# Optimization experiments

Hardware: AMD Instinct MI355X
Metric: run time of the kernel (lower is better)

## Reference

```python
"""Two-layer hybrid decoder trunk (YOCO-style dual path).

Layer 0 (self-decoder half): pre-RMSNorm -> one combined projection producing
q | k | v | per-head forget logits | SiLU gate -> QK-norm -> causal forgetting
attention (FoX: softmax logits plus cumulative log forget-gate bias, no rotary),
swept in 128-query blocks -> output * silu(gate) -> output projection -> residual.

Shared K/V: RMSNorm of the residual stream after the last A layer, one K/V
projection (4 KV heads), key QK-norm and partial rotary, computed once.

Layer 1 (cross-decoder half): pre-RMSNorm -> one combined projection producing
q | SiLU gate -> QK-norm, partial rotary (first 16 of 64 dims, theta 5e5) ->
sliding-window (128) grouped-query attention over the shared K/V with learned
per-head attention sinks, in banded 128-blocks -> output * silu(gate) ->
output projection -> residual.

Inputs: x (BATCH, SEQ, D_MODEL) float32, positions (SEQ,) int32, plus weights.
Output: (BATCH, SEQ, D_MODEL).
"""
import jax, jax.numpy as jnp
from jax import lax

D_MODEL = 1024
BATCH = 8
SEQ = 2048
DEPTH = 2

HEAD_DIM = 64
N_HEADS_A = D_MODEL // HEAD_DIM
WIDTH_A = N_HEADS_A * HEAD_DIM
N_Q_HEADS_B = D_MODEL // HEAD_DIM
N_KV_HEADS_B = 4
WIDTH_B = N_Q_HEADS_B * HEAD_DIM
KV_WIDTH_B = N_KV_HEADS_B * HEAD_DIM
WINDOW = 128
Q_BLOCK = 128
ROT_DIM = HEAD_DIM // 4
ROPE_THETA = 500000.0
EPS = 1e-6
N_A_LAYERS = DEPTH // 2
N_B_LAYERS = DEPTH - N_A_LAYERS


def rmsnorm(x, g):
    xf = x.astype(jnp.float32)
    y = xf * lax.rsqrt(jnp.mean(xf * xf, axis=-1, keepdims=True) + EPS)
    return (y * g.astype(jnp.float32)).astype(x.dtype)


def partial_rope(x, positions):
    x_rot, x_pass = x[..., :ROT_DIM], x[..., ROT_DIM:]
    half = ROT_DIM // 2
    inv_freq = jnp.power(jnp.float32(ROPE_THETA), -jnp.arange(0, ROT_DIM, 2, dtype=jnp.float32) / ROT_DIM)
    ang = positions.astype(jnp.float32)[:, None] * inv_freq[None, :]
    cos = jnp.cos(ang)[None, :, None, :]
    sin = jnp.sin(ang)[None, :, None, :]
    xr = x_rot.astype(jnp.float32)
    x1, x2 = xr[..., :half], xr[..., half:]
    rot = jnp.concatenate([x1 * cos - x2 * sin, x1 * sin + x2 * cos], axis=-1)
    return jnp.concatenate([rot.astype(x.dtype), x_pass], axis=-1)


def fox_attention(q, k, v, log_f):
    b, s, h, d = q.shape
    nb = s // Q_BLOCK
    scale = HEAD_DIM ** -0.5
    c = jnp.cumsum(log_f, axis=1)
    c_k = jnp.transpose(c, (0, 2, 1))
    q_blocks = jnp.moveaxis(q.reshape(b, nb, Q_BLOCK, h, d), 1, 0)
    c_blocks = jnp.moveaxis(c_k.reshape(b, h, nb, Q_BLOCK), 2, 0)
    k_pos = jnp.arange(s)

    def block(args):
        idx, qi, ci = args
        logits = jnp.einsum('bqhd,bkhd->bhqk', qi, k, preferred_element_type=jnp.float32) * scale
        logits = logits + ci[..., :, None] - c_k[..., None, :]
        q_pos = idx * Q_BLOCK + jnp.arange(Q_BLOCK)
        causal = k_pos[None, :] <= q_pos[:, None]
        logits = jnp.where(causal, logits, -jnp.inf)
        p = jax.nn.softmax(logits, axis=-1)
        return jnp.einsum('bhqk,bkhd->bqhd', p.astype(v.dtype), v)

    out = lax.map(block, (jnp.arange(nb), q_blocks, c_blocks))
    return jnp.moveaxis(out, 0, 1).reshape(b, s, h, d)


def swa_sink_attention(q, k, v, sinks):
    b, s, hq, d = q.shape
    hkv = k.shape[2]
    g = hq // hkv
    nb = s // WINDOW
    scale = HEAD_DIM ** -0.5
    qb = q.reshape(b, nb, WINDOW, hkv, g, d)
    pad = ((0, 0), (WINDOW, 0), (0, 0), (0, 0))
    kb = jnp.pad(k, pad).reshape(b, nb + 1, WINDOW, hkv, d)
    vb = jnp.pad(v, pad).reshape(b, nb + 1, WINDOW, hkv, d)
    k_band = jnp.concatenate([kb[:, :-1], kb[:, 1:]], axis=2)
    v_band = jnp.concatenate([vb[:, :-1], vb[:, 1:]], axis=2)
    logits = jnp.einsum('bnqhgd,bnkhd->bnhgqk', qb, k_band, preferred_element_type=jnp.float32) * scale
    diff = (jnp.arange(WINDOW)[:, None] + WINDOW) - jnp.arange(2 * WINDOW)[None, :]
    in_window = (diff >= 0) & (diff < WINDOW)
    k_abs = jnp.arange(nb)[:, None] * WINDOW + jnp.arange(2 * WINDOW)[None, :] - WINDOW
    valid = in_window[None] & (k_abs >= 0)[:, None, :]
    logits = jnp.where(valid[None, :, None, None], logits, -jnp.inf)
    sink = jnp.broadcast_to(sinks.astype(jnp.float32).reshape(1, 1, hkv, g, 1, 1), logits.shape[:-1] + (1,))
    probs = jax.nn.softmax(jnp.concatenate([logits, sink], axis=-1), axis=-1)[..., :-1]
    out = jnp.einsum('bnhgqk,bnkhd->bnqhgd', probs.astype(v.dtype), v_band)
    return out.reshape(b, s, hq, d)


def setup_inputs(seed: int = 0) -> dict:
    key = jax.random.key(seed)
    ks = jax.random.split(key, 20)
    f32 = jnp.float32
    in_a = 3 * WIDTH_A + N_HEADS_A + WIDTH_A
    in_b = WIDTH_B + WIDTH_B
    return {
        "x": jax.random.normal(ks[0], (BATCH, SEQ, D_MODEL), f32),
        "positions": jnp.arange(SEQ, dtype=jnp.int32),
        "norm_a_g": 1.0 + 0.02 * jax.random.normal(ks[1], (N_A_LAYERS, D_MODEL), f32),
        "w_in_a": jax.random.normal(ks[2], (N_A_LAYERS, D_MODEL, in_a), f32) * D_MODEL ** -0.5,
        "b_forget": 3.0 + 0.1 * jax.random.normal(ks[3], (N_A_LAYERS, N_HEADS_A), f32),
        "qnorm_a_g": 1.0 + 0.02 * jax.random.normal(ks[4], (N_A_LAYERS, HEAD_DIM), f32),
        "knorm_a_g": 1.0 + 0.02 * jax.random.normal(ks[5], (N_A_LAYERS, HEAD_DIM), f32),
        "w_out_a": jax.random.normal(ks[6], (N_A_LAYERS, WIDTH_A, D_MODEL), f32) * WIDTH_A ** -0.5,
        "kv_norm_g": 1.0 + 0.02 * jax.random.normal(ks[7], (D_MODEL,), f32),
        "w_kv": jax.random.normal(ks[8], (D_MODEL, 2 * KV_WIDTH_B), f32) * D_MODEL ** -0.5,
        "knorm_b_g": 1.0 + 0.02 * jax.random.normal(ks[9], (HEAD_DIM,), f32),
        "norm_b_g": 1.0 + 0.02 * jax.random.normal(ks[10], (N_B_LAYERS, D_MODEL), f32),
        "w_in_b": jax.random.normal(ks[11], (N_B_LAYERS, D_MODEL, in_b), f32) * D_MODEL ** -0.5,
        "qnorm_b_g": 1.0 + 0.02 * jax.random.normal(ks[12], (N_B_LAYERS, HEAD_DIM), f32),
        "sinks": 0.5 * jax.random.normal(ks[13], (N_B_LAYERS, N_Q_HEADS_B), f32),
        "w_out_b": jax.random.normal(ks[14], (N_B_LAYERS, WIDTH_B, D_MODEL), f32) * WIDTH_B ** -0.5,
    }


def reference(x, positions, norm_a_g, w_in_a, b_forget, qnorm_a_g, knorm_a_g, w_out_a,
              kv_norm_g, w_kv, knorm_b_g, norm_b_g, w_in_b, qnorm_b_g, sinks, w_out_b):
    b, s, _ = x.shape
    h = x
    k_shared = None
    v_shared = None
    for layer in range(DEPTH):
        if layer < N_A_LAYERS:
            i = layer
            u = rmsnorm(h, norm_a_g[i])
            proj = u @ w_in_a[i]
            q, k, v, f_logit, gate = jnp.split(
                proj, [WIDTH_A, 2 * WIDTH_A, 3 * WIDTH_A, 3 * WIDTH_A + N_HEADS_A], axis=-1)
            q = rmsnorm(q.reshape(b, s, N_HEADS_A, HEAD_DIM), qnorm_a_g[i])
            k = rmsnorm(k.reshape(b, s, N_HEADS_A, HEAD_DIM), knorm_a_g[i])
            v = v.reshape(b, s, N_HEADS_A, HEAD_DIM)
            log_f = jax.nn.log_sigmoid((f_logit + b_forget[i]).astype(jnp.float32))
            o = fox_attention(q, k, v, log_f).reshape(b, s, WIDTH_A)
            h = h + (o * jax.nn.silu(gate)) @ w_out_a[i]
        else:
            if layer == N_A_LAYERS:
                u_kv = rmsnorm(h, kv_norm_g)
                k_s, v_s = jnp.split(u_kv @ w_kv, [KV_WIDTH_B], axis=-1)
                k_shared = partial_rope(rmsnorm(k_s.reshape(b, s, N_KV_HEADS_B, HEAD_DIM), knorm_b_g), positions)
                v_shared = v_s.reshape(b, s, N_KV_HEADS_B, HEAD_DIM)
            j = layer - N_A_LAYERS
            u = rmsnorm(h, norm_b_g[j])
            q, gate = jnp.split(u @ w_in_b[j], [WIDTH_B], axis=-1)
            q = partial_rope(rmsnorm(q.reshape(b, s, N_Q_HEADS_B, HEAD_DIM), qnorm_b_g[j]), positions)
            o = swa_sink_attention(q, k_shared, v_shared, sinks[j]).reshape(b, s, WIDTH_B)
            h = h + (o * jax.nn.silu(gate)) @ w_out_b[j]
    return h
```

## Files before the change

kernel.hip:

```cpp
#define MK_CUTS 0
#define NAIVE_MASK 0
#include <hip/hip_runtime.h>
#include <stdint.h>
#include <cstdio>
#include <cmath>

typedef unsigned short bf16_t;
typedef short bf16x8 __attribute__((ext_vector_type(8)));
typedef float f32x4 __attribute__((ext_vector_type(4)));

constexpr int BATCH = 8, SEQ = 2048, DM = 1024, NH = 16, HD = 64, M = BATCH * SEQ;
constexpr int KVW = 256;
constexpr int NA = 4096;
constexpr int NB = 2560;
constexpr int WINA = 4112;
constexpr float EPS = 1e-6f;
constexpr float LOG2E = 1.4426950408889634f;
constexpr float C2 = 0.125f * LOG2E;

constexpr size_t MiB = 1u << 20;
constexpr size_t WS_CTL = 0;
constexpr size_t WS_WTA = 2 * MiB;
constexpr size_t WS_WTOA = 10 * MiB;
constexpr size_t WS_WTB = 12 * MiB;
// ... 340 lines not shown
#pragma unroll
                for (int m = 0; m < 4; ++m) { const int r = row0 + ai * HALF + m * 16;
#pragma unroll
                    for (int bj = 0; bj < 2; ++bj) { f32x4 y0 = acc[ai][bj][m][0], y1 = acc[ai][bj][m][1];
                        if (kind == 3) {
#pragma unroll
                            for (int i = 0; i < 4; ++i) { y0[i] = silu1(y0[i]); y1[i] = silu1(y1[i]); } }
                        u32x4 w; w.x = cvtpk(y0[0], y0[1]); w.y = cvtpk(y0[2], y0[3]); w.z = cvtpk(y1[0], y1[1]); w.w = cvtpk(y1[2], y1[3]);
                        *(u32x4*)(dcol + (size_t)r * pitch + bj * HALF) = w; } }
        }
    }
};

struct EpiRes1 {
    static constexpr bool PERM = false, AFTER_DRAIN = true;
    const float* x; float* out; bf16_t* hb; float* ss1;
    __device__ __forceinline__ void fused(f32x4 (&acc)[2][2][4][2], const Unit& u, int wr, int wc, int fr, int fq, PG8_LAS unsigned char* lds, int wid, int lane) const {
        PG8_LAS float* Pp = (PG8_LAS float*)lds;
        const int col0 = u.pn * BM + wc * 32 + 4 * fq;
#pragma unroll
        for (int ai = 0; ai < 2; ++ai)
#pragma unroll
            for (int m = 0; m < 4; ++m) { const int rl = ai * HALF + wr * 64 + m * 16 + fr; const size_t off = (size_t)(u.pm * BM + rl) * 1024 + col0; float ss = 0.f;
#pragma unroll
                for (int bj = 0; bj < 2; ++bj)
#pragma unroll
                    for (int n = 0; n < 2; ++n) { const f32x4 h = *(const f32x4*)(x + off + bj * HALF + n * 16) + acc[ai][bj][m][n];
                        *(f32x4*)(out + off + bj * HALF + n * 16) = h; ss += (h[0] * h[0] + h[1] * h[1]) + (h[2] * h[2] + h[3] * h[3]);
                        unsigned w0 = cvtpk(h[0], h[1]), w1 = cvtpk(h[2], h[3]); *(unsigned long long*)(hb + off + bj * HALF + n * 16) = (unsigned long long)w0 | ((unsigned long long)w1 << 32); }
                ss += __shfl_xor(ss, 16); ss += __shfl_xor(ss, 32);
                if (fq == 0) Pp[rl * 4 + wc] = ss;
                if (m & 1) asm volatile("" ::: "memory"); }
        asm volatile("s_waitcnt lgkmcnt(0)" ::: "memory"); __builtin_amdgcn_s_barrier(); asm volatile("" ::: "memory");
        const int t = wid * 64 + lane;
        if (t < 256) { const f32x4 pp = *(const PG8_LAS f32x4*)(Pp + t * 4); ss1[(size_t)(u.pm * BM + t) * 4 + u.pn] = (pp[0] + pp[1]) + (pp[2] + pp[3]); }
    }
};
struct EpiRes2 {
    static constexpr bool PERM = false, AFTER_DRAIN = true;
    float* out;
    __device__ __forceinline__ void fused(f32x4 (&acc)[2][2][4][2], const Unit& u, int wr, int wc, int fr, int fq, PG8_LAS unsigned char* lds, int wid, int lane) const {
        const int col0 = u.pn * BM + wc * 32 + 4 * fq;
#pragma unroll
        for (int ai = 0; ai < 2; ++ai)
#pragma unroll
            for (int m = 0; m < 4; ++m) { const size_t off = (size_t)(u.pm * BM + ai * HALF + wr * 64 + m * 16 + fr) * 1024 + col0;
#pragma unroll
                for (int bj = 0; bj < 2; ++bj)
#pragma unroll
                    for (int n = 0; n < 2; ++n) { float* o = out + off + bj * HALF + n * 16; *(f32x4*)o = *(const f32x4*)o + acc[ai][bj][m][n]; }
// ... 162 lines not shown
  for (int d0 = 0; d0 < 2; ++d0) { s16x4 lo[4], hi[4];
    #pragma unroll
    for (int ks = 0; ks < 4; ++ks) {
      asm volatile("ds_read_b64_tr_b16 %0,%1 offset:%c2" : "=&v"(lo[ks]) : "v"(vb), "i"(d0 * 4096 + ks * 1024) : "memory");
      asm volatile("ds_read_b64_tr_b16 %0,%1 offset:%c2" : "=&v"(hi[ks]) : "v"(vb), "i"(d0 * 4096 + ks * 1024 + 512) : "memory"); }
    asm volatile("s_waitcnt lgkmcnt(0)" ::: "memory"); SBAR();
    #define PK(k) (bf16x8){lo[k][0], lo[k][1], lo[k][2], lo[k][3], hi[k][0], hi[k][1], hi[k][2], hi[k][3]}
    o[d0] = __builtin_amdgcn_mfma_f32_32x32x16_bf16(pa0, PK(0), o[d0], 0, 0, 0);
    o[d0] = __builtin_amdgcn_mfma_f32_32x32x16_bf16(pa1, PK(1), o[d0], 0, 0, 0);
    o[d0] = __builtin_amdgcn_mfma_f32_32x32x16_bf16(pa2, PK(2), o[d0], 0, 0, 0);
    o[d0] = __builtin_amdgcn_mfma_f32_32x32x16_bf16(pa3, PK(3), o[d0], 0, 0, 0);
    #undef PK
  }
}

struct AUnit { int b, kvh, hq, q0, T0; };
template <int MODE> __device__ __forceinline__ void attn_unit(const AUnit u, const AUnit un, bool has_prev, bool has_next, bf16x8 (&qr)[4], const bf16* Q, const bf16* __restrict__ K, const bf16* __restrict__ V, const bf16* __restrict__ G, bf16* O, const float* ckb, const float* sinks, char* shm) {
  constexpr int KP = MODE ? 256 : 1024;
  constexpr int QROWS = MODE ? 128 : 256;
  int tid_ = threadIdx.x; asm volatile("" : "+v"(tid_));
  const int tid = tid_, lane = tid & 63, r32 = lane & 31, hi = lane >> 5; const int wid = __builtin_amdgcn_readfirstlane(tid >> 6);
  const int hw = MODE ? u.hq + (wid >> 2) : u.hq, rw = MODE ? 32 * (wid & 3) : 32 * wid;
  const long rowbase = (long)u.b * SEQ; const int q0 = u.q0, T0 = u.T0;
  const int NT = (q0 + QROWS) / KVBLK - T0;
  const bf16* Kh = K + (rowbase + (long)T0 * KVBLK) * KP + u.kvh * D, *Vh = V + (rowbase + (long)T0 * KVBLK) * KP + u.kvh * D;
  const unsigned lds0 = (unsigned)(uintptr_t)shm;
  const lds_cptr shm3 = (lds_cptr)shm;
  const unsigned koff = (unsigned)(lane * KP + wid * 8) * 2u;
  const unsigned voff = (unsigned)((16 * (wid & 3) + (lane >> 2)) * KP + (wid >> 2) * 32 + (lane & 3) * 8) * 2u;
  const unsigned kdst = lds0 + LDS_K + wid * 1024, vdst = lds0 + LDS_V + wid * 1024;
  #define DMA_K(t, slot) glds16(Kh + (long)(t) * KVBLK * KP, koff, (unsigned)__builtin_amdgcn_readfirstlane(kdst + (slot)))
  #define DMA_V(t, slot) glds16(Vh + (long)(t) * KVBLK * KP, voff, (unsigned)__builtin_amdgcn_readfirstlane(vdst + (slot)))
  const int vb0 = (int)(lds0 + LDS_V) + ((lane >> 4) & 1) * 32 + (lane & 3) * 8 + (4 * hi + ((lane & 15) >> 2)) * 64;
  bf16x8 kf[8];
  const lds_cptr kp0 = shm3 + LDS_K + hi * 1024 + r32 * 16; const lds_cptr vp0 = shm3 + LDS_V + ((lane >> 4) & 1) * 32 + (lane & 3) * 8 + (4 * hi + ((lane & 15) >> 2)) * 64;
  const __attribute__((address_space(3))) f32x4* bup = (const __attribute__((address_space(3))) f32x4*)(shm3 + LDS_BU) + hi;
  if (!has_prev) {
    DMA_K(0, 0); DMA_V(0, 0); DMA_K(1, SLOTB);
    const bf16* Qw = Q + (rowbase + q0 + rw) * DM + hw * D;
    #pragma unroll
    for (int d0 = 0; d0 < 4; ++d0) qr[d0] = *reinterpret_cast<const bf16x8*>(&Qw[(long)r32 * DM + d0 * 16 + hi * 8]);
    if (MODE == 0) {
      const float* ck = ckb + (size_t)(u.b * 16 + u.hq) * SEQ;
      const int nk = q0 + QROWS; const float cref = __hip_atomic_load((float*)ck + (nk - 1), __ATOMIC_RELAXED, __HIP_MEMORY_SCOPE_AGENT);
      const int k0 = tid * 4;
      if (k0 < nk) { const f32x4 c = *(const f32x4*)(ck + k0); *(f32x4*)((float*)(shm + LDS_BU) + k0) = (f32x4){cref, cref, cref, cref} - c; }
    }
    DMA_K(2, 2 * SLOTB);
  }
  float l_reg = 0.f; f32x16 o[2]; o[0] = f32x16{}; o[1] = f32x16{};
  const int dq = rw + r32 - (T0 * KVBLK - q0) - 4 * hi;
  #define CMASK(P0, P1, t) do { if (MODE == 1 || (t) >= NT - 4) amask<MODE>(P0, P1, dq - 64 * (t)); } while (0)
  #define MFMA32(a, b, c) __builtin_amdgcn_mfma_f32_32x32x16_bf16(a, b, c, 0, 0, 0)
  #define CI(X) (MODE ? f32x16{} : (X))
  #define BLD(P, base, j0) do { if (MODE == 0) { const f32x4 u_ = bup[(base) + 2 * (j0)], v_ = bup[(base) + 2 * (j0) + 2]; \
      P[4 * (j0)] = u_[0]; P[4 * (j0) + 1] = u_[1]; P[4 * (j0) + 2] = u_[2]; P[4 * (j0) + 3] = u_[3]; P[4 * (j0) + 4] = v_[0]; P[4 * (j0) + 5] = v_[1]; P[4 * (j0) + 6] = v_[2]; P[4 * (j0) + 7] = v_[3]; } } while (0)
  f32x16 pA0, pA1, pB0, pB1;
  int sl_prev = 0, sl_cur = 0, sl_next = SLOTB;
  #define ROT() do { sl_prev = sl_cur; sl_cur = sl_next; sl_next = (sl_next == (NSLOT - 1) * SLOTB) ? 0 : sl_next + SLOTB; } while (0)
  WAIT_BAR(3);
  if (MODE == 0) { BLD(pA0, 0, 0); BLD(pA0, 0, 2); BLD(pA1, 8, 0); BLD(pA1, 8, 2); }
  { const char* kb = shm + LDS_K + hi * 1024 + r32 * 16;
    #pragma unroll
    for (int d0 = 0; d0 < 4; ++d0) {
// ... 51 lines not shown
    STEP(pB0, pB1, pA0, pA1, t, true, true, true);     WAIT_BAR(2); ROT();
    STEP(pA0, pA1, pB0, pB1, t + 1, true, true, true); WAIT_BAR(2); ROT();
  }
  #undef CMASK
  #define CMASK(P0, P1, t) do { if (MODE == 1 || (t) >= NT - 4) amask<MODE>(P0, P1, dq - 64 * (t)); } while (0)
  #define ENDW(tt) do { if ((tt) + 3 < NT) { WAIT_BAR(2); } else if ((tt) + 2 < NT) { WAIT_BAR(1); } else { WAIT_BAR(0); } } while (0)
  for (; t + 1 < NT; t += 2) {
    STEP(pB0, pB1, pA0, pA1, t, (t + 3 < NT), (t + 1 < NT), (t + 1 < NT));         ENDW(t);     ROT();
    STEP(pA0, pA1, pB0, pB1, t + 1, (t + 4 < NT), (t + 2 < NT), (t + 2 < NT));     ENDW(t + 1); ROT();
  }
  STEP(pB0, pB1, pA0, pA1, NT - 1, false, false, false);
  u32x4 gv[4];
  { const bf16* Gw0 = G + (rowbase + q0 + rw) * DM + hw * D;
    #pragma unroll
    for (int i = 0; i < 4; ++i) gv[i] = *(const u32x4*)(Gw0 + (long)(i * 8 + (lane >> 3)) * DM + (lane & 7) * 8); }
  f32x4 cn = {}; float crefn = 0.f; const int k0n = tid * 4, nkn = un.q0 + QROWS;
  if (has_next) {
    const int hwn = MODE ? un.hq + (wid >> 2) : un.hq;
    const bf16* Qn = Q + ((long)un.b * SEQ + un.q0 + rw) * DM + hwn * D;
    #pragma unroll
    for (int d0 = 0; d0 < 4; ++d0) qr[d0] = *reinterpret_cast<const bf16x8*>(&Qn[(long)r32 * DM + d0 * 16 + hi * 8]);
    if (MODE == 0) { const float* ckn = ckb + (size_t)(un.b * 16 + un.hq) * SEQ; crefn = __hip_atomic_load((float*)ckn + (nkn - 1), __ATOMIC_RELAXED, __HIP_MEMORY_SCOPE_AGENT); if (k0n < nkn) cn = *(const f32x4*)(ckn + k0n); }
  }
  { float sacc = pB0[0] + pB0[1]; _Pragma("unroll") for (int r = 2; r < 16; ++r) sacc += pB0[r]; _Pragma("unroll") for (int r = 0; r < 16; ++r) sacc += pB1[r]; l_reg += sacc;
    pw0 = (u32x4){PKW(pB0, 0), PKW(pB0, 2), PKW(pB0, 4), PKW(pB0, 6)}; pw1 = (u32x4){PKW(pB0, 8), PKW(pB0, 10), PKW(pB0, 12), PKW(pB0, 14)}; pw2 = (u32x4){PKW(pB1, 0), PKW(pB1, 2), PKW(pB1, 4), PKW(pB1, 6)}; pw3 = (u32x4){PKW(pB1, 8), PKW(pB1, 10), PKW(pB1, 12), PKW(pB1, 14)};
    SBAR(); pv(o, vb0 + sl_cur, PAF(0), PAF(1), PAF(2), PAF(3)); }
  asm volatile("s_waitcnt lgkmcnt(0)\n\ts_barrier" ::: "memory");
  if (has_next) {
    if (MODE == 0) { if (k0n < nkn) *(f32x4*)((float*)(shm + LDS_BU) + k0n) = (f32x4){crefn, crefn, crefn, crefn} - cn; }
    const bf16* Khn = K + ((long)un.b * SEQ + (long)un.T0 * KVBLK) * KP + un.kvh * D, *Vhn = V + ((long)un.b * SEQ + (long)un.T0 * KVBLK) * KP + un.kvh * D;
    glds16(Khn, koff, (unsigned)__builtin_amdgcn_readfirstlane(kdst)); glds16(Vhn, voff, (unsigned)__builtin_amdgcn_readfirstlane(vdst));
    glds16(Khn + (long)KVBLK * KP, koff, (unsigned)__builtin_amdgcn_readfirstlane(kdst + SLOTB)); glds16(Khn + 2L * KVBLK * KP, koff, (unsigned)__builtin_amdgcn_readfirstlane(kdst + 2 * SLOTB));
  }
  #undef PKW
  #undef PAF
  #undef VFR
  #undef PIN
  #undef GAPA
  #undef GAPB
  #undef EX
  #undef VRD
  #undef KRD
  #undef BRD
  #undef STEP
  #undef ENDW
// ... 170 lines not shown
#pragma unroll
            for (int r = 0; r < 4; ++r) a[r * 16 + h] += (v[r][j][0] * w[0] + v[r][j][1] * w[1]) + (v[r][j][2] * w[2] + v[r][j][3] * w[3]);
            if (j == 3) asm volatile("" ::: "memory"); }
#define TR_STEP(OFF) { const bool up = (lane & OFF) != 0; _Pragma("unroll") for (int i = 0; i < OFF; ++i) { const float keep = up ? a[i + OFF] : a[i]; const float send = up ? a[i] : a[i + OFF]; a[i] = keep + __shfl_xor(send, OFF); } }
    TR_STEP(32) TR_STEP(16) TR_STEP(8) TR_STEP(4) TR_STEP(2) TR_STEP(1)
#undef TR_STEP
    const int rsel = lane >> 4, h = lane & 15;
    const float rsd = rsel == 0 ? rstd[0] : rsel == 1 ? rstd[1] : rsel == 2 ? rstd[2] : rstd[3];
    const float z = a[0] * rsd + p.b_forget[h];
    const float lf = fminf(z, 0.f) - log1pf(expf(-fabsf(z)));
    const int row = m0 + rsel, b = row / SEQ, s = row % SEQ;
    LF[((size_t)b * 16 + h) * SEQ + s] = lf;
    if (lane < 4) RS0[m0 + lane] = lane == 0 ? rstd[0] : lane == 1 ? rstd[1] : lane == 2 ? rstd[2] : rstd[3];
}
__device__ __forceinline__ void p0_prologue(Frame& F, const P& p) {
    bf16_t* WTA = (bf16_t*)(p.ws + WS_WTA); bf16_t* WTOA = (bf16_t*)(p.ws + WS_WTOA); bf16_t* WTB = (bf16_t*)(p.ws + WS_WTB); bf16_t* WTOB = (bf16_t*)(p.ws + WS_WTOB);
    LAS float* scr = (LAS float*)(F.lds + RING_OFF + F.wave * 8192);
    LAS float* WFl = (LAS float*)(F.lds + RING_OFF + 65536);
    const int gw = F.vcu * NWAVES + F.wave, NGW = F.G * NWAVES;
    { float wv[32], gv[32];
#pragma unroll
      for (int i = 0; i < 32; ++i) { const int e = F.tid + i * (NWAVES * 64), k = e >> 4, h = e & 15; wv[i] = p.w_in_a[(size_t)k * WINA + 3072 + h]; gv[i] = p.norm_a_g[k]; }
#pragma unroll
      for (int i = 0; i < 32; ++i) { const int e = F.tid + i * (NWAVES * 64), k = e >> 4, h = e & 15; WFl[h * 1024 + k] = gv[i] * wv[i]; } }
    __syncthreads();
    for (int rg = gw; rg < M / 4; rg += NGW) p0_rows4(F, p, rg * 4, WFl);
    constexpr int I_A = 16 * 128, I_OA = 16 * 32, I_KV = 16 * 16, I_B = 16 * 64, I_OB = 16 * 32, NITEMS = I_A + I_OA + I_KV + I_B + I_OB;
    for (int it = gw; it < NITEMS; it += NGW) {
        int r = it;
        if (r < I_A) { const int kb = r / 128, n0 = 32 * (r % 128); p0_transpose_item(p.w_in_a, WINA, n0 + (n0 >= 3072 ? 16 : 0), p.norm_a_g, WTA + (size_t)n0 * 1024, scr, 64 * kb, F.lane); continue; } r -= I_A;
        if (r < I_OA) { const int kb = r / 32, n0 = 32 * (r % 32); p0_transpose_item(p.w_out_a, 1024, n0, nullptr, WTOA + (size_t)n0 * 1024, scr, 64 * kb, F.lane); continue; } r -= I_OA;
        if (r < I_KV) { const int kb = r / 16, n0 = 32 * (r % 16); p0_transpose_item(p.w_kv, 512, n0, p.kv_norm_g, WTB + (size_t)n0 * 1024, scr, 64 * kb, F.lane); continue; } r -= I_KV;
        if (r < I_B) { const int kb = r / 64, n0 = 32 * (r % 64); p0_transpose_item(p.w_in_b, 2048, n0, p.norm_b_g, WTB + (size_t)(512 + n0) * 1024, scr, 64 * kb, F.lane); continue; } r -= I_B;
        { const int kb = r / 32, n0 = 32 * (r % 32); p0_transpose_item(p.w_out_b, 1024, n0, nullptr, WTOB + (size_t)n0 * 1024, scr, 64 * kb, F.lane); }
    }
    { const int gt = (F.G - 1 - F.vcu) * (NWAVES * 64) + F.tid;
      if (gt < 2048 * 8) { float* ROPE = (float*)(p.ws + WS_ROPE); const int s = gt >> 3, f = gt & 7; double sn, cs; sincos_d((double)p.positions[s] * p.invf[f], sn, cs); ROPE[gt] = (float)cs; ROPE[2048 * 8 + gt] = (float)sn; } }
    __syncthreads();
}
__device__ __forceinline__ void p1_scan(Frame& F, const P& p) {
    LAS double* wsum = (LAS double*)(F.lds + RING_OFF);
    const float* LF = (const float*)(p.ws + WS_LF); float* CK2 = (float*)(p.ws + WS_CK2);
    for (int job = (int)blockIdx.x; job < 2 * BATCH * NH; job += F.G) {
        const int bh = job >> 1, half = job & 1;
        const f32x4 v = *(const f32x4*)(LF + (size_t)bh * SEQ + F.tid * 4);
        const double l0 = (double)v[0], l1 = l0 + (double)v[1], l2 = l1 + (double)v[2], l3 = l2 + (double)v[3]; double incl = l3;
#pragma unroll
        for (int o = 1; o < 64; o <<= 1) { const double t = __shfl_up(incl, o); if (F.lane >= o) incl += t; }
        if (F.lane == 63) wsum[F.wave] = incl;
        __syncthreads();
        double base = 0.0;
#pragma unroll
        for (int w = 0; w < NWAVES; ++w) { const double t = wsum[w]; if (w < F.wave) base += t; }
        const double excl = base + incl - l3, L2E = 1.4426950408889634;
        if ((F.tid >> 8) == half) *(f32x4*)(CK2 + (size_t)bh * SEQ + F.tid * 4) = (f32x4){(float)((excl + l0) * L2E), (float)((excl + l1) * L2E), (float)((excl + l2) * L2E), (float)((excl + l3) * L2E)};
        __syncthreads();
    }
}
template <int MODE> __device__ __forceinline__ attn_body::AUnit attn_unit_of(int pv, int i) {
    attn_body::AUnit u;
    if (MODE == 0) { const int bh = pv >> 1, s = pv & 1, qb = (i == 0) ? s : (i == 1) ? 3 - s : (i == 2) ? 4 + s : 7 - s;
        u.b = bh >> 4; u.kvh = bh & 15; u.hq = bh & 15; u.q0 = 256 * qb; u.T0 = 0; }
    else { const int j = pv & 7, kvh = (pv >> 3) & 3, b = pv >> 5, qb = 2 * j + (i >> 1), hp = i & 1;
        u.b = b; u.kvh = kvh; u.hq = kvh * 4 + hp * 2; u.q0 = 128 * qb; u.T0 = qb > 0 ? 2 * qb - 2 : 0; }
    return u;
}
template <int MODE> __device__ __forceinline__ void attn_phase(Frame& F, const P& p, char* lds, bool dry) {
    typedef attn_body::bf16 abf;
    abf* Q = (abf*)(p.ws + (MODE ? WS_K0 : WS_Q0)); const abf* K = (const abf*)(p.ws + (MODE ? WS_G0 : WS_K0)); const abf* V = (const abf*)(p.ws + (MODE ? WS_G0 + 8 * MiB : WS_V0)); const abf* G = (const abf*)(p.ws + (MODE ? WS_V0 : WS_G0));
    abf* O = dry ? (abf*)(p.ws + WS_DUMMY) : Q;
    const float* ckb = (const float*)(p.ws + WS_CK2);
    attn_body::bf16x8 qr[4];
    const int n_units = F.vcu < 256 ? 4 * ((255 - F.vcu) / F.G + 1) : 0;
#pragma unroll 1
    for (int k = 0; k < n_units; ++k) {
        const int pv = F.vcu + (k >> 2) * F.G, pvn = F.vcu + ((k + 1) >> 2) * F.G;
        const attn_body::AUnit u = attn_unit_of<MODE>(pv, k & 3), un = attn_unit_of<MODE>(pvn, (k + 1) & 3);
        attn_body::attn_unit<MODE>(u, un, k > 0, k + 1 < n_units, qr, Q, K, V, G, O, ckb, p.sinks, lds);
    }
}

#ifndef PROBE_PHASE
#define PROBE_PHASE (-1)
#endif
#ifndef PROBE_REPS
#define PROBE_REPS 0
#endif
#define REPLOOP(k) for (int rep_ = (PROBE_PHASE == (k)) ? -(PROBE_REPS) : 0; rep_ <= 0; ++rep_)
#define DRY (rep_ < 0)
#define REPSEAM(k) do { if (DRY) xcd_barrier(bar); else SEAM(k); } while (0)
struct Args { P p; int ph_lo, ph_hi, li, pad; };
__global__ void __launch_bounds__(NWAVES * 64, 2) mk_fwd(Args args) {
    extern __shared__ __attribute__((aligned(16))) unsigned char lds[];
// ... 7 lines not shown
    for (int u = F.tid; u < (XCH_OFF - LDSCTL_OFF) / 4; u += NWAVES * 64) ((LAS unsigned*)(F.lds + LDSCTL_OFF))[u] = 0u;
    __syncthreads();
    const int lo = args.ph_lo, hi = args.ph_hi;
    XcdBarrier bar; bar.bar = (unsigned*)(F.ctl + CW_BAR) + args.li * XCD_BAR_WORDS; bar.x = 0; bar.st = nullptr;
    if (hi - lo > 1 || PROBE_REPS > 0) bar = xcd_barrier_post((unsigned*)(F.ctl + CW_BAR) + args.li * XCD_BAR_WORDS, F.MISC + 8);
#ifndef PHASE_MASK
#define PHASE_MASK 127
#endif
#define IN(k) (((PHASE_MASK >> (k)) & 1) && lo <= (k) && (k) < hi)
#define SEAM(k) do { if (IN(k) && IN((k) + 1)) xcd_barrier(bar); } while (0)
    PG8_LAS float* xch = (PG8_LAS float*)(F.lds + XCH_OFF);

    if (IN(0)) REPLOOP(0) { p0_prologue(F, p); REPSEAM(0); }

    if (IN(1)) REPLOOP(1) {
        p1_scan(F, p);
        pg8::Gemm g{(const pg8::bf16_t*)(p.ws + WS_XB), (const pg8::bf16_t*)(p.ws + WS_WTA), M, NA, 1024}; pg8::StaticOrder S; S.init(M, NA, F.G, (int)blockIdx.x);
        pg8::EpiProj<0> E{(const float*)(p.ws + WS_RS0), p.qnorm_a_g, p.knorm_a_g, nullptr, (pg8::bf16_t*)(p.ws + WS_Q0), xch};
        pg8::gemm_phase<pg8::EpiProj<0>, pg8::StaticOrder, true, true>(F.lds + RING_OFF, g, S, E);
        REPSEAM(1);
    }
    if (IN(2)) { static_assert(attn_body::ATTN_LDS_BYTES <= RING_BYTES, "attention body geometry vs frame"); REPLOOP(2) { attn_phase<0>(F, p, (char*)lds + RING_OFF, DRY); REPSEAM(2); } }
    if (IN(3)) REPLOOP(3) {
        pg8::Gemm g{(const pg8::bf16_t*)(p.ws + WS_Q0), (const pg8::bf16_t*)(p.ws + WS_WTOA), M, 1024, 1024}; pg8::StaticOrder S; S.init(M, 1024, F.G, (int)blockIdx.x);
        pg8::EpiRes1 E{p.x, p.out, (pg8::bf16_t*)(p.ws + WS_XB), (float*)(p.ws + WS_SS1)};
        pg8::gemm_phase<pg8::EpiRes1, pg8::StaticOrder, false, true>(F.lds + RING_OFF, g, S, E);
        REPSEAM(3);
    }
    if (IN(4)) REPLOOP(4) {
        pg8::Gemm g{(const pg8::bf16_t*)(p.ws + WS_XB), (const pg8::bf16_t*)(p.ws + WS_WTB), M, NB, 1024}; pg8::StaticOrder S; S.init(M, NB, F.G, (int)blockIdx.x);
        pg8::EpiProj<1> E{(const float*)(p.ws + WS_SS1), p.qnorm_b_g, p.knorm_b_g, (const float*)(p.ws + WS_ROPE), (pg8::bf16_t*)(p.ws + WS_K0), xch};
// ... 17 lines not shown
#endif
#ifndef NAIVE_MASK
#define NAIVE_MASK 0
#endif
extern "C" void kernel_launch(void* const* d_in, const int* in_sizes, int n_in, void* d_out, int out_size, void* d_ws, size_t ws_size, hipStream_t stream) {
    static int grid = 0;
    if (grid == 0) {
        if (n_in != 16 || out_size != M * DM || ws_size < WS_DUMMY + 64 * MiB) { fprintf(stderr, "kernel_launch: unexpected shapes (n_in %d out %d ws %zu); nothing launched\n", n_in, out_size, ws_size); grid = -1; return; }
        int dev = 0, cus = 0, per_cu = 0;
        if (hipGetDevice(&dev) != hipSuccess || hipDeviceGetAttribute(&cus, hipDeviceAttributeMultiprocessorCount, dev) != hipSuccess) { fprintf(stderr, "kernel_launch: hipGetDevice / hipDeviceGetAttribute failed\n"); grid = -1; return; }
        if (hipFuncSetAttribute((const void*)mk_fwd, hipFuncAttributeMaxDynamicSharedMemorySize, LDS_BYTES) != hipSuccess) { fprintf(stderr, "kernel_launch: hipFuncSetAttribute failed\n"); grid = -1; return; }
        if (hipOccupancyMaxActiveBlocksPerMultiprocessor(&per_cu, (const void*)mk_fwd, NWAVES * 64, LDS_BYTES) != hipSuccess || per_cu < 1)
            fprintf(stderr, "kernel_launch: note: the occupancy query reports %d workgroups per CU\n", per_cu);
        (void)hipGetLastError();
        grid = cus;
        if (grid != 256) fprintf(stderr, "kernel_launch: %d CUs; this kernel is built for 256 (one 256x256 unit per workgroup in the out-projection phases)\n", grid);
    }
    if (grid < 0) return;
    if (hipMemsetAsync((char*)d_ws + WS_CTL, 0, CTL_ZERO_BYTES, stream) != hipSuccess) { fprintf(stderr, "kernel_launch: hipMemsetAsync of the control words failed\n"); return; }
    Args a{};
    P& p = a.p;
    p.x = (const float*)d_in[0]; p.positions = (const int*)d_in[1]; p.norm_a_g = (const float*)d_in[2]; p.w_in_a = (const float*)d_in[3]; p.b_forget = (const float*)d_in[4];
    p.qnorm_a_g = (const float*)d_in[5]; p.knorm_a_g = (const float*)d_in[6]; p.w_out_a = (const float*)d_in[7]; p.kv_norm_g = (const float*)d_in[8]; p.w_kv = (const float*)d_in[9];
    p.knorm_b_g = (const float*)d_in[10]; p.norm_b_g = (const float*)d_in[11]; p.w_in_b = (const float*)d_in[12]; p.qnorm_b_g = (const float*)d_in[13]; p.sinks = (const float*)d_in[14];
    p.w_out_b = (const float*)d_in[15]; p.out = (float*)d_out; p.ws = (unsigned char*)d_ws;
    for (int i = 0; i < 8; ++i) p.invf[i] = std::pow(500000.0, -(double)i / 8.0);
    int lo = 0, li = 0;
    for (int ph = 0; ph < N_PHASES; ++ph) {
        const bool naive = (NAIVE_MASK >> ph) & 1;
        if (naive) {
            switch (ph) {
                case 0: k_prep_weights<<<2048, 256, 0, stream>>>(p); k_prep_x<<<M / 4, 256, 0, stream>>>(p); break;
                case 1: k_scan<<<BATCH * NH, 256, 0, stream>>>(p); k_gemm_naive<0><<<dim3(NA / 64, M / 64), 256, 0, stream>>>(p); break;
                case 2: k_attn_naive<0><<<dim3(SEQ / 64, BATCH * NH), 256, 0, stream>>>(p); break;
                case 3: k_gemm_naive<1><<<dim3(1024 / 64, M / 64), 256, 0, stream>>>(p); k_rowstat<<<M / 4, 256, 0, stream>>>(p); break;
                case 4: k_gemm_naive<2><<<dim3(NB / 64, M / 64), 256, 0, stream>>>(p); break;
                case 5: k_attn_naive<1><<<dim3(SEQ / 64, BATCH * NH), 256, 0, stream>>>(p); break;
                default: k_gemm_naive<3><<<dim3(1024 / 64, M / 64), 256, 0, stream>>>(p); break;
            }
            lo = ph + 1; continue;
        }
        const bool cut_after = (ph == N_PHASES - 1) || ((MK_CUTS >> ph) & 1) || ((NAIVE_MASK >> (ph + 1)) & 1);
        if (cut_after) {
            a.ph_lo = lo; a.ph_hi = ph + 1; a.li = li++;
            hipLaunchKernelGGL(mk_fwd, dim3(grid), dim3(NWAVES * 64), LDS_BYTES, stream, a);
            const hipError_t le = hipPeekAtLastError();
            if (le != hipSuccess) { fprintf(stderr, "kernel_launch: launch of phases [%d,%d) failed: %s\n", lo, ph + 1, hipGetErrorName(le)); break; }
            lo = ph + 1;
        }
// ... 3 lines not shown
```

Baseline: 544.4 us.

## Move scan and late weight transposes into attention phase; defer residual stores

The FoX cumulative-sum scan is moved from the projection GEMM phase into the attention phase. Each workgroup now computes its own head's scan into LDS and builds the bias table from there, so it no longer goes through a global buffer with atomic loads. Transposing the later weights (out-proj A, KV, in-proj B, out-proj B) is moved out of the prologue and into the start of attention phase 0, letting it overlap the first K/V DMA. The residual epilogue now writes its fp32 output after the row-sum exchange rather than interleaved with it. The grid is fixed at exactly one attention stream per workgroup on 256 CUs, and the launch now refuses other CU counts.

Measured after the change: 538.1 us. No clear change (-1.2%).

```diff
diff --git a/kernel.hip b/kernel.hip
--- a/kernel.hip
+++ b/kernel.hip
@@ -378,6 +378,7 @@
 
 struct EpiRes1 {
     static constexpr bool PERM = false, AFTER_DRAIN = true;
+    static constexpr int LATE_STORES = 32;
     const float* x; float* out; bf16_t* hb; float* ss1;
     __device__ __forceinline__ void fused(f32x4 (&acc)[2][2][4][2], const Unit& u, int wr, int wc, int fr, int fq, PG8_LAS unsigned char* lds, int wid, int lane) const {
         PG8_LAS float* Pp = (PG8_LAS float*)lds;
@@ -389,8 +390,8 @@
 #pragma unroll
                 for (int bj = 0; bj < 2; ++bj)
 #pragma unroll
-                    for (int n = 0; n < 2; ++n) { const f32x4 h = *(const f32x4*)(x + off + bj * HALF + n * 16) + acc[ai][bj][m][n];
-                        *(f32x4*)(out + off + bj * HALF + n * 16) = h; ss += (h[0] * h[0] + h[1] * h[1]) + (h[2] * h[2] + h[3] * h[3]);
+                    for (int n = 0; n < 2; ++n) { const f32x4 h = *(const f32x4*)(x + off + bj * HALF + n * 16) + acc[ai][bj][m][n]; acc[ai][bj][m][n] = h;
+                        ss += (h[0] * h[0] + h[1] * h[1]) + (h[2] * h[2] + h[3] * h[3]);
                         unsigned w0 = cvtpk(h[0], h[1]), w1 = cvtpk(h[2], h[3]); *(unsigned long long*)(hb + off + bj * HALF + n * 16) = (unsigned long long)w0 | ((unsigned long long)w1 << 32); }
                 ss += __shfl_xor(ss, 16); ss += __shfl_xor(ss, 32);
                 if (fq == 0) Pp[rl * 4 + wc] = ss;
@@ -398,6 +399,16 @@
         asm volatile("s_waitcnt lgkmcnt(0)" ::: "memory"); __builtin_amdgcn_s_barrier(); asm volatile("" ::: "memory");
         const int t = wid * 64 + lane;
         if (t < 256) { const f32x4 pp = *(const PG8_LAS f32x4*)(Pp + t * 4); ss1[(size_t)(u.pm * BM + t) * 4 + u.pn] = (pp[0] + pp[1]) + (pp[2] + pp[3]); }
+        asm volatile("" ::: "memory");
+#pragma unroll
+        for (int ai = 0; ai < 2; ++ai)
+#pragma unroll
+            for (int m = 0; m < 4; ++m) { const size_t off = (size_t)(u.pm * BM + ai * HALF + wr * 64 + m * 16 + fr) * 1024 + col0;
+#pragma unroll
+                for (int bj = 0; bj < 2; ++bj)
+#pragma unroll
+                    for (int n = 0; n < 2; ++n) *(f32x4*)(out + off + bj * HALF + n * 16) = acc[ai][bj][m][n]; }
+        asm volatile("" ::: "memory");
     }
 };
 struct EpiRes2 {
@@ -590,16 +601,46 @@
   }
 }
 
-struct AUnit { int b, kvh, hq, q0, T0; };
-template <int MODE> __device__ __forceinline__ void attn_unit(const AUnit u, const AUnit un, bool has_prev, bool has_next, bf16x8 (&qr)[4], const bf16* Q, const bf16* __restrict__ K, const bf16* __restrict__ V, const bf16* __restrict__ G, bf16* O, const float* ckb, const float* sinks, char* shm) {
+struct AUnit { int b, hq, qb;
+  template <int MODE> __device__ __forceinline__ int kvh() const { return MODE ? (hq >> 2) : hq; }
+  template <int MODE> __device__ __forceinline__ int q0() const { return MODE ? 128 * qb : 256 * qb; }
+  template <int MODE> __device__ __forceinline__ int T0() const { return MODE ? (qb > 0 ? 2 * qb - 2 : 0) : 0; } };
+struct APtrs { const bf16* Q; const bf16* K; const bf16* V; const bf16* G; bf16* O; };
+template <int MODE> __device__ __forceinline__ APtrs attn_ptrs(unsigned char* ws, bool dry) {
+  constexpr size_t Mi = (size_t)1 << 20; APtrs a;
+  if (MODE == 0) { a.Q = (const bf16*)(ws + 56 * Mi); a.K = (const bf16*)(ws + 88 * Mi); a.V = (const bf16*)(ws + 120 * Mi); a.G = (const bf16*)(ws + 152 * Mi); }
+  else { a.Q = (const bf16*)(ws + 88 * Mi); a.K = (const bf16*)(ws + 152 * Mi); a.V = (const bf16*)(ws + 160 * Mi); a.G = (const bf16*)(ws + 120 * Mi); }
+  a.O = dry ? (bf16*)(ws + 184 * Mi) : (bf16*)a.Q; return a;
+}
+__device__ __forceinline__ void bias_table(const __attribute__((address_space(3))) float* ctab, char* shm, int nk, int tid) {
+  const float cref = ctab[nk - 1]; const int k0 = tid * 4;
+  if (k0 < nk) { const f32x4 c = *(const __attribute__((address_space(3))) f32x4*)(ctab + k0); *(f32x4*)((float*)(shm + LDS_BU) + k0) = (f32x4){cref, cref, cref, cref} - c; }
+}
+template <int MODE> __device__ __forceinline__ void attn_start(const AUnit u, bf16x8 (&qr)[4], unsigned char* ws, char* shm) {
+  constexpr int KP = MODE ? 256 : 1024; const APtrs A = attn_ptrs<MODE>(ws, false); const bf16* Q = A.Q; const bf16* K = A.K; const bf16* V = A.V;
+  const int tid = threadIdx.x, lane = tid & 63, r32 = lane & 31, hi = lane >> 5; const int wid = __builtin_amdgcn_readfirstlane(tid >> 6);
+  const int hw = MODE ? u.hq + (wid >> 2) : u.hq, rw = MODE ? 32 * (wid & 3) : 32 * wid;
+  const long rowbase = (long)u.b * SEQ;
+  const bf16* Kh = K + (rowbase + (long)u.T0<MODE>() * KVBLK) * KP + u.kvh<MODE>() * D, *Vh = V + (rowbase + (long)u.T0<MODE>() * KVBLK) * KP + u.kvh<MODE>() * D;
+  const unsigned lds0 = (unsigned)(uintptr_t)shm;
+  const unsigned koff = (unsigned)(lane * KP + wid * 8) * 2u, voff = (unsigned)((16 * (wid & 3) + (lane >> 2)) * KP + (wid >> 2) * 32 + (lane & 3) * 8) * 2u;
+  const unsigned kdst = lds0 + LDS_K + wid * 1024, vdst = lds0 + LDS_V + wid * 1024;
+  glds16(Kh, koff, (unsigned)__builtin_amdgcn_readfirstlane(kdst)); glds16(Vh, voff, (unsigned)__builtin_amdgcn_readfirstlane(vdst));
+  glds16(Kh + (long)KVBLK * KP, koff, (unsigned)__builtin_amdgcn_readfirstlane(kdst + SLOTB)); glds16(Kh + 2L * KVBLK * KP, koff, (unsigned)__builtin_amdgcn_readfirstlane(kdst + 2 * SLOTB));
+  const bf16* Qw = Q + (rowbase + u.q0<MODE>() + rw) * DM + hw * D;
+  #pragma unroll
+  for (int d0 = 0; d0 < 4; ++d0) qr[d0] = *reinterpret_cast<const bf16x8*>(&Qw[(long)r32 * DM + d0 * 16 + hi * 8]);
+}
+template <int MODE> __device__ __forceinline__ void attn_unit(const AUnit u, const AUnit un, bool has_next, bool dry, bf16x8 (&qr)[4], unsigned char* ws, const __attribute__((address_space(3))) float* ctab, const float* sinks, char* shm) {
   constexpr int KP = MODE ? 256 : 1024;
+  const APtrs A = attn_ptrs<MODE>(ws, dry); const bf16* Q = A.Q; const bf16* K = A.K; const bf16* V = A.V; const bf16* G = A.G; bf16* O = A.O;
   constexpr int QROWS = MODE ? 128 : 256;
   int tid_ = threadIdx.x; asm volatile("" : "+v"(tid_));
   const int tid = tid_, lane = tid & 63, r32 = lane & 31, hi = lane >> 5; const int wid = __builtin_amdgcn_readfirstlane(tid >> 6);
   const int hw = MODE ? u.hq + (wid >> 2) : u.hq, rw = MODE ? 32 * (wid & 3) : 32 * wid;
-  const long rowbase = (long)u.b * SEQ; const int q0 = u.q0, T0 = u.T0;
+  const long rowbase = (long)u.b * SEQ; const int q0 = u.q0<MODE>(), T0 = u.T0<MODE>();
   const int NT = (q0 + QROWS) / KVBLK - T0;
-  const bf16* Kh = K + (rowbase + (long)T0 * KVBLK) * KP + u.kvh * D, *Vh = V + (rowbase + (long)T0 * KVBLK) * KP + u.kvh * D;
+  const bf16* Kh = K + (rowbase + (long)T0 * KVBLK) * KP + u.kvh<MODE>() * D, *Vh = V + (rowbase + (long)T0 * KVBLK) * KP + u.kvh<MODE>() * D;
   const unsigned lds0 = (unsigned)(uintptr_t)shm;
   const lds_cptr shm3 = (lds_cptr)shm;
   const unsigned koff = (unsigned)(lane * KP + wid * 8) * 2u;
@@ -611,19 +652,6 @@
   bf16x8 kf[8];
   const lds_cptr kp0 = shm3 + LDS_K + hi * 1024 + r32 * 16; const lds_cptr vp0 = shm3 + LDS_V + ((lane >> 4) & 1) * 32 + (lane & 3) * 8 + (4 * hi + ((lane & 15) >> 2)) * 64;
   const __attribute__((address_space(3))) f32x4* bup = (const __attribute__((address_space(3))) f32x4*)(shm3 + LDS_BU) + hi;
-  if (!has_prev) {
-    DMA_K(0, 0); DMA_V(0, 0); DMA_K(1, SLOTB);
-    const bf16* Qw = Q + (rowbase + q0 + rw) * DM + hw * D;
-    #pragma unroll
-    for (int d0 = 0; d0 < 4; ++d0) qr[d0] = *reinterpret_cast<const bf16x8*>(&Qw[(long)r32 * DM + d0 * 16 + hi * 8]);
-    if (MODE == 0) {
-      const float* ck = ckb + (size_t)(u.b * 16 + u.hq) * SEQ;
-      const int nk = q0 + QROWS; const float cref = __hip_atomic_load((float*)ck + (nk - 1), __ATOMIC_RELAXED, __HIP_MEMORY_SCOPE_AGENT);
-      const int k0 = tid * 4;
-      if (k0 < nk) { const f32x4 c = *(const f32x4*)(ck + k0); *(f32x4*)((float*)(shm + LDS_BU) + k0) = (f32x4){cref, cref, cref, cref} - c; }
-    }
-    DMA_K(2, 2 * SLOTB);
-  }
   float l_reg = 0.f; f32x16 o[2]; o[0] = f32x16{}; o[1] = f32x16{};
   const int dq = rw + r32 - (T0 * KVBLK - q0) - 4 * hi;
   #define CMASK(P0, P1, t) do { if (MODE == 1 || (t) >= NT - 4) amask<MODE>(P0, P1, dq - 64 * (t)); } while (0)
@@ -705,21 +733,19 @@
   { const bf16* Gw0 = G + (rowbase + q0 + rw) * DM + hw * D;
     #pragma unroll
     for (int i = 0; i < 4; ++i) gv[i] = *(const u32x4*)(Gw0 + (long)(i * 8 + (lane >> 3)) * DM + (lane & 7) * 8); }
-  f32x4 cn = {}; float crefn = 0.f; const int k0n = tid * 4, nkn = un.q0 + QROWS;
   if (has_next) {
     const int hwn = MODE ? un.hq + (wid >> 2) : un.hq;
-    const bf16* Qn = Q + ((long)un.b * SEQ + un.q0 + rw) * DM + hwn * D;
+    const bf16* Qn = Q + ((long)un.b * SEQ + un.q0<MODE>() + rw) * DM + hwn * D;
     #pragma unroll
     for (int d0 = 0; d0 < 4; ++d0) qr[d0] = *reinterpret_cast<const bf16x8*>(&Qn[(long)r32 * DM + d0 * 16 + hi * 8]);
-    if (MODE == 0) { const float* ckn = ckb + (size_t)(un.b * 16 + un.hq) * SEQ; crefn = __hip_atomic_load((float*)ckn + (nkn - 1), __ATOMIC_RELAXED, __HIP_MEMORY_SCOPE_AGENT); if (k0n < nkn) cn = *(const f32x4*)(ckn + k0n); }
   }
   { float sacc = pB0[0] + pB0[1]; _Pragma("unroll") for (int r = 2; r < 16; ++r) sacc += pB0[r]; _Pragma("unroll") for (int r = 0; r < 16; ++r) sacc += pB1[r]; l_reg += sacc;
     pw0 = (u32x4){PKW(pB0, 0), PKW(pB0, 2), PKW(pB0, 4), PKW(pB0, 6)}; pw1 = (u32x4){PKW(pB0, 8), PKW(pB0, 10), PKW(pB0, 12), PKW(pB0, 14)}; pw2 = (u32x4){PKW(pB1, 0), PKW(pB1, 2), PKW(pB1, 4), PKW(pB1, 6)}; pw3 = (u32x4){PKW(pB1, 8), PKW(pB1, 10), PKW(pB1, 12), PKW(pB1, 14)};
     SBAR(); pv(o, vb0 + sl_cur, PAF(0), PAF(1), PAF(2), PAF(3)); }
   asm volatile("s_waitcnt lgkmcnt(0)\n\ts_barrier" ::: "memory");
   if (has_next) {
-    if (MODE == 0) { if (k0n < nkn) *(f32x4*)((float*)(shm + LDS_BU) + k0n) = (f32x4){crefn, crefn, crefn, crefn} - cn; }
-    const bf16* Khn = K + ((long)un.b * SEQ + (long)un.T0 * KVBLK) * KP + un.kvh * D, *Vhn = V + ((long)un.b * SEQ + (long)un.T0 * KVBLK) * KP + un.kvh * D;
+    if (MODE == 0) bias_table(ctab, shm, un.q0<MODE>() + QROWS, tid);
+    const bf16* Khn = K + ((long)un.b * SEQ + (long)un.T0<MODE>() * KVBLK) * KP + un.kvh<MODE>() * D, *Vhn = V + ((long)un.b * SEQ + (long)un.T0<MODE>() * KVBLK) * KP + un.kvh<MODE>() * D;
     glds16(Khn, koff, (unsigned)__builtin_amdgcn_readfirstlane(kdst)); glds16(Vhn, voff, (unsigned)__builtin_amdgcn_readfirstlane(vdst));
     glds16(Khn + (long)KVBLK * KP, koff, (unsigned)__builtin_amdgcn_readfirstlane(kdst + SLOTB)); glds16(Khn + 2L * KVBLK * KP, koff, (unsigned)__builtin_amdgcn_readfirstlane(kdst + 2 * SLOTB));
   }
@@ -920,7 +946,6 @@
     if (lane < 4) RS0[m0 + lane] = lane == 0 ? rstd[0] : lane == 1 ? rstd[1] : lane == 2 ? rstd[2] : rstd[3];
 }
 __device__ __forceinline__ void p0_prologue(Frame& F, const P& p) {
-    bf16_t* WTA = (bf16_t*)(p.ws + WS_WTA); bf16_t* WTOA = (bf16_t*)(p.ws + WS_WTOA); bf16_t* WTB = (bf16_t*)(p.ws + WS_WTB); bf16_t* WTOB = (bf16_t*)(p.ws + WS_WTOB);
     LAS float* scr = (LAS float*)(F.lds + RING_OFF + F.wave * 8192);
     LAS float* WFl = (LAS float*)(F.lds + RING_OFF + 65536);
     const int gw = F.vcu * NWAVES + F.wave, NGW = F.G * NWAVES;
@@ -931,58 +956,59 @@
       for (int i = 0; i < 32; ++i) { const int e = F.tid + i * (NWAVES * 64), k = e >> 4, h = e & 15; WFl[h * 1024 + k] = gv[i] * wv[i]; } }
     __syncthreads();
     for (int rg = gw; rg < M / 4; rg += NGW) p0_rows4(F, p, rg * 4, WFl);
-    constexpr int I_A = 16 * 128, I_OA = 16 * 32, I_KV = 16 * 16, I_B = 16 * 64, I_OB = 16 * 32, NITEMS = I_A + I_OA + I_KV + I_B + I_OB;
+    constexpr int I_A = 16 * 128;
+    for (int it = gw; it < I_A; it += NGW) { const int kb = it / 128, n0 = 32 * (it % 128); p0_transpose_item(p.w_in_a, WINA, n0 + (n0 >= 3072 ? 16 : 0), p.norm_a_g, (bf16_t*)(p.ws + WS_WTA) + (size_t)n0 * 1024, scr, 64 * kb, F.lane); }
+    { const int gt = (F.G - 1 - F.vcu) * (NWAVES * 64) + F.tid;
+      if (gt < 2048 * 8) { float* ROPE = (float*)(p.ws + WS_ROPE); const int s = gt >> 3, f = gt & 7; double sn, cs; sincos_d((double)p.positions[s] * p.invf[f], sn, cs); ROPE[gt] = (float)cs; ROPE[2048 * 8 + gt] = (float)sn; } }
+    __syncthreads();
+}
+__device__ __forceinline__ void p2_scan(Frame& F, const P& p, int bh, LAS float* ctab, LAS double* wsum) {
+    const float* LF = (const float*)(p.ws + WS_LF);
+    const f32x4 v = *(const f32x4*)(LF + (size_t)bh * SEQ + F.tid * 4);
+    const double l0 = (double)v[0], l1 = l0 + (double)v[1], l2 = l1 + (double)v[2], l3 = l2 + (double)v[3]; double incl = l3;
+#pragma unroll
+    for (int o = 1; o < 64; o <<= 1) { const double t = __shfl_up(incl, o); if (F.lane >= o) incl += t; }
+    if (F.lane == 63) wsum[F.wave] = incl;
+    __syncthreads();
+    double base = 0.0;
+#pragma unroll
+    for (int w = 0; w < NWAVES; ++w) { const double t = wsum[w]; if (w < F.wave) base += t; }
+    const double excl = base + incl - l3, L2E = 1.4426950408889634;
+    *(LAS f32x4*)(ctab + F.tid * 4) = (f32x4){(float)((excl + l0) * L2E), (float)((excl + l1) * L2E), (float)((excl + l2) * L2E), (float)((excl + l3) * L2E)};
+    __syncthreads();
+}
+__device__ __forceinline__ void p2_late_weights(Frame& F, const P& p, LAS float* scr) {
+    bf16_t* WTOA = (bf16_t*)(p.ws + WS_WTOA); bf16_t* WTB = (bf16_t*)(p.ws + WS_WTB); bf16_t* WTOB = (bf16_t*)(p.ws + WS_WTOB);
+    const int gw = F.vcu * NWAVES + F.wave, NGW = F.G * NWAVES;
+    constexpr int I_OA = 16 * 32, I_KV = 16 * 16, I_B = 16 * 64, I_OB = 16 * 32, NITEMS = I_OA + I_KV + I_B + I_OB;
     for (int it = gw; it < NITEMS; it += NGW) {
         int r = it;
-        if (r < I_A) { const int kb = r / 128, n0 = 32 * (r % 128); p0_transpose_item(p.w_in_a, WINA, n0 + (n0 >= 3072 ? 16 : 0), p.norm_a_g, WTA + (size_t)n0 * 1024, scr, 64 * kb, F.lane); continue; } r -= I_A;
         if (r < I_OA) { const int kb = r / 32, n0 = 32 * (r % 32); p0_transpose_item(p.w_out_a, 1024, n0, nullptr, WTOA + (size_t)n0 * 1024, scr, 64 * kb, F.lane); continue; } r -= I_OA;
         if (r < I_KV) { const int kb = r / 16, n0 = 32 * (r % 16); p0_transpose_item(p.w_kv, 512, n0, p.kv_norm_g, WTB + (size_t)n0 * 1024, scr, 64 * kb, F.lane); continue; } r -= I_KV;
         if (r < I_B) { const int kb = r / 64, n0 = 32 * (r % 64); p0_transpose_item(p.w_in_b, 2048, n0, p.norm_b_g, WTB + (size_t)(512 + n0) * 1024, scr, 64 * kb, F.lane); continue; } r -= I_B;
         { const int kb = r / 32, n0 = 32 * (r % 32); p0_transpose_item(p.w_out_b, 1024, n0, nullptr, WTOB + (size_t)n0 * 1024, scr, 64 * kb, F.lane); }
     }
-    { const int gt = (F.G - 1 - F.vcu) * (NWAVES * 64) + F.tid;
-      if (gt < 2048 * 8) { float* ROPE = (float*)(p.ws + WS_ROPE); const int s = gt >> 3, f = gt & 7; double sn, cs; sincos_d((double)p.positions[s] * p.invf[f], sn, cs); ROPE[gt] = (float)cs; ROPE[2048 * 8 + gt] = (float)sn; } }
-    __syncthreads();
-}
-__device__ __forceinline__ void p1_scan(Frame& F, const P& p) {
-    LAS double* wsum = (LAS double*)(F.lds + RING_OFF);
-    const float* LF = (const float*)(p.ws + WS_LF); float* CK2 = (float*)(p.ws + WS_CK2);
-    for (int job = (int)blockIdx.x; job < 2 * BATCH * NH; job += F.G) {
-        const int bh = job >> 1, half = job & 1;
-        const f32x4 v = *(const f32x4*)(LF + (size_t)bh * SEQ + F.tid * 4);
-        const double l0 = (double)v[0], l1 = l0 + (double)v[1], l2 = l1 + (double)v[2], l3 = l2 + (double)v[3]; double incl = l3;
-#pragma unroll
-        for (int o = 1; o < 64; o <<= 1) { const double t = __shfl_up(incl, o); if (F.lane >= o) incl += t; }
-        if (F.lane == 63) wsum[F.wave] = incl;
-        __syncthreads();
-        double base = 0.0;
-#pragma unroll
-        for (int w = 0; w < NWAVES; ++w) { const double t = wsum[w]; if (w < F.wave) base += t; }
-        const double excl = base + incl - l3, L2E = 1.4426950408889634;
-        if ((F.tid >> 8) == half) *(f32x4*)(CK2 + (size_t)bh * SEQ + F.tid * 4) = (f32x4){(float)((excl + l0) * L2E), (float)((excl + l1) * L2E), (float)((excl + l2) * L2E), (float)((excl + l3) * L2E)};
-        __syncthreads();
-    }
 }
 template <int MODE> __device__ __forceinline__ attn_body::AUnit attn_unit_of(int pv, int i) {
     attn_body::AUnit u;
-    if (MODE == 0) { const int bh = pv >> 1, s = pv & 1, qb = (i == 0) ? s : (i == 1) ? 3 - s : (i == 2) ? 4 + s : 7 - s;
-        u.b = bh >> 4; u.kvh = bh & 15; u.hq = bh & 15; u.q0 = 256 * qb; u.T0 = 0; }
-    else { const int j = pv & 7, kvh = (pv >> 3) & 3, b = pv >> 5, qb = 2 * j + (i >> 1), hp = i & 1;
-        u.b = b; u.kvh = kvh; u.hq = kvh * 4 + hp * 2; u.q0 = 128 * qb; u.T0 = qb > 0 ? 2 * qb - 2 : 0; }
+    if (MODE == 0) { const int bh = pv >> 1, s = pv & 1; u.b = bh >> 4; u.hq = bh & 15; u.qb = (i == 0) ? s : (i == 1) ? 3 - s : (i == 2) ? 4 + s : 7 - s; }
+    else { const int j = pv & 7, kvh = (pv >> 3) & 3; u.b = pv >> 5; u.hq = kvh * 4 + (i & 1) * 2; u.qb = 2 * j + (i >> 1); }
     return u;
 }
 template <int MODE> __device__ __forceinline__ void attn_phase(Frame& F, const P& p, char* lds, bool dry) {
-    typedef attn_body::bf16 abf;
-    abf* Q = (abf*)(p.ws + (MODE ? WS_K0 : WS_Q0)); const abf* K = (const abf*)(p.ws + (MODE ? WS_G0 : WS_K0)); const abf* V = (const abf*)(p.ws + (MODE ? WS_G0 + 8 * MiB : WS_V0)); const abf* G = (const abf*)(p.ws + (MODE ? WS_V0 : WS_G0));
-    abf* O = dry ? (abf*)(p.ws + WS_DUMMY) : Q;
-    const float* ckb = (const float*)(p.ws + WS_CK2);
+    static_assert(WS_Q0 == 56 * MiB && WS_K0 == 88 * MiB && WS_V0 == 120 * MiB && WS_G0 == 152 * MiB && WS_DUMMY == 184 * MiB, "attn_body::attn_ptrs hard-codes the d_ws map");
+    LAS float* ctab = (LAS float*)(F.lds + XCH_OFF);
     attn_body::bf16x8 qr[4];
-    const int n_units = F.vcu < 256 ? 4 * ((255 - F.vcu) / F.G + 1) : 0;
+    const int pv = F.vcu;
+    if (pv < 256) {
+        if (MODE == 0) p2_late_weights(F, p, (LAS float*)(F.lds + RING_OFF + attn_body::LDS_OST + F.wave * 8192));
+        attn_body::attn_start<MODE>(attn_unit_of<MODE>(pv, 0), qr, p.ws, lds);
+        if (MODE == 0) {
+            p2_scan(F, p, pv >> 1, ctab, (LAS double*)(F.lds + RING_OFF + attn_body::LDS_WS));
+            attn_body::bias_table(ctab, lds, 256 * attn_unit_of<MODE>(pv, 0).qb + 256, F.tid);
+        }
 #pragma unroll 1
-    for (int k = 0; k < n_units; ++k) {
-        const int pv = F.vcu + (k >> 2) * F.G, pvn = F.vcu + ((k + 1) >> 2) * F.G;
-        const attn_body::AUnit u = attn_unit_of<MODE>(pv, k & 3), un = attn_unit_of<MODE>(pvn, (k + 1) & 3);
-        attn_body::attn_unit<MODE>(u, un, k > 0, k + 1 < n_units, qr, Q, K, V, G, O, ckb, p.sinks, lds);
+        for (int i = 0; i < 4; ++i) attn_body::attn_unit<MODE>(attn_unit_of<MODE>(pv, i), attn_unit_of<MODE>(pv, i + 1), i < 3, dry, qr, p.ws, ctab, p.sinks, lds);
     }
 }
 
@@ -1020,7 +1046,6 @@
     if (IN(0)) REPLOOP(0) { p0_prologue(F, p); REPSEAM(0); }
 
     if (IN(1)) REPLOOP(1) {
-        p1_scan(F, p);
         pg8::Gemm g{(const pg8::bf16_t*)(p.ws + WS_XB), (const pg8::bf16_t*)(p.ws + WS_WTA), M, NA, 1024}; pg8::StaticOrder S; S.init(M, NA, F.G, (int)blockIdx.x);
         pg8::EpiProj<0> E{(const float*)(p.ws + WS_RS0), p.qnorm_a_g, p.knorm_a_g, nullptr, (pg8::bf16_t*)(p.ws + WS_Q0), xch};
         pg8::gemm_phase<pg8::EpiProj<0>, pg8::StaticOrder, true, true>(F.lds + RING_OFF, g, S, E);
@@ -1068,7 +1093,7 @@
             fprintf(stderr, "kernel_launch: note: the occupancy query reports %d workgroups per CU\n", per_cu);
         (void)hipGetLastError();
         grid = cus;
-        if (grid != 256) fprintf(stderr, "kernel_launch: %d CUs; this kernel is built for 256 (one 256x256 unit per workgroup in the out-projection phases)\n", grid);
+        if (grid != 256) { fprintf(stderr, "kernel_launch: %d CUs; this kernel is built for exactly 256 (one workgroup per CU; one 256x256 unit per workgroup in the out-projection phases, one attention stream per workgroup); nothing launched\n", grid); grid = -1; return; }
     }
     if (grid < 0) return;
     if (hipMemsetAsync((char*)d_ws + WS_CTL, 0, CTL_ZERO_BYTES, stream) != hipSuccess) { fprintf(stderr, "kernel_launch: hipMemsetAsync of the control words failed\n"); return; }
@@ -1085,8 +1110,8 @@
         if (naive) {
             switch (ph) {
                 case 0: k_prep_weights<<<2048, 256, 0, stream>>>(p); k_prep_x<<<M / 4, 256, 0, stream>>>(p); break;
-                case 1: k_scan<<<BATCH * NH, 256, 0, stream>>>(p); k_gemm_naive<0><<<dim3(NA / 64, M / 64), 256, 0, stream>>>(p); break;
-                case 2: k_attn_naive<0><<<dim3(SEQ / 64, BATCH * NH), 256, 0, stream>>>(p); break;
+                case 1: k_gemm_naive<0><<<dim3(NA / 64, M / 64), 256, 0, stream>>>(p); break;
+                case 2: k_prep_weights<<<2048, 256, 0, stream>>>(p); k_scan<<<BATCH * NH, 256, 0, stream>>>(p); k_attn_naive<0><<<dim3(SEQ / 64, BATCH * NH), 256, 0, stream>>>(p); break;
                 case 3: k_gemm_naive<1><<<dim3(1024 / 64, M / 64), 256, 0, stream>>>(p); k_rowstat<<<M / 4, 256, 0, stream>>>(p); break;
                 case 4: k_gemm_naive<2><<<dim3(NB / 64, M / 64), 256, 0, stream>>>(p); break;
                 case 5: k_attn_naive<1><<<dim3(SEQ / 64, BATCH * NH), 256, 0, stream>>>(p); break;
```
